# Kernel tuning notes

Hardware: AMD Instinct MI355X
Metric: run time of the kernel (lower is better)

## Reference

```python
"""Two layers of a hybrid diffusion / flow-matching backbone over latent tokens.

Inputs:
  x      (BATCH, SEQ, D_MODEL)     noisy latent tokens (flattened grid, row = t // GRID_W, col = t % GRID_W)
  c      (BATCH, D_MODEL)          per-sample conditioning vector (timestep + pooled condition)
  ctx    (BATCH, CTX_LEN, D_MODEL) context tokens (un-noised prefix, same trunk weights)
  c_ctx  (D_MODEL,)                learned constant modulation vector for context tokens
  plus all learned parameters (stacked over DEPTH).
Output:
  (BATCH, SEQ, D_MODEL) latent stream after 2 layers and a final RMSNorm.

Per layer (pre-RMSNorm, adaLN shift/scale/gate, plain residual adds):
  1. half-step SwiGLU FFN (macaron, residual weight 1/2)
  2. token mixing with parallel head groups from ONE combined input projection:
       group A: bidirectional RG-LRU (Griffin recurrent block, 8 heads x 64),
       group B: chunked spatial-gating MLP (gMLP, 4 groups x 128, chunks of 128 = 2 grid rows),
     outputs concatenated over head groups into ONE output projection
  3. half-step SwiGLU FFN (macaron, residual weight 1/2)
Context tokens use the same weights, modulated by c_ctx, and only read context; the latent
RG-LRU scans start from the final context scan state of the same direction.
"""
import jax, jax.numpy as jnp
from jax import lax

D_MODEL = 1024
BATCH = 4
SEQ = 8192
DEPTH = 2

GRID_W = 64
CTX_LEN = 256
EPS = 1e-6
D_FF = 2816
LRU_WIDTH = 512
LRU_HEADS = 8
LRU_HEAD_DIM = LRU_WIDTH // LRU_HEADS
CONV_WIDTH = 4
CONV_LEFT = 2
RG_C = 8.0
MLP_GROUPS = 4
MLP_GROUP_DIM = 128
MLP_WIDTH = MLP_GROUPS * MLP_GROUP_DIM
CHUNK = 128
ROWS_PER_CHUNK = CHUNK // GRID_W
MIX_WIDTH = LRU_WIDTH + MLP_WIDTH
IN_PROJ_WIDTH = 2 * LRU_WIDTH + 2 * MLP_WIDTH
N_MOD = 9


def rmsnorm(x, g):
    x32 = x.astype(jnp.float32)
    y = x32 * lax.rsqrt(jnp.mean(x32 * x32, axis=-1, keepdims=True) + EPS)
    return (y * g.astype(jnp.float32)).astype(x.dtype)


def layernorm(x, g):
    x32 = x.astype(jnp.float32)
    mu = jnp.mean(x32, axis=-1, keepdims=True)
    xc = x32 - mu
    y = xc * lax.rsqrt(jnp.mean(xc * xc, axis=-1, keepdims=True) + EPS)
    return (y * g.astype(jnp.float32)).astype(x.dtype)


def modulate(z, shift, scale):
    return z * (1.0 + scale) + shift


def swiglu(z, w_in, w_out):
    gate, up = jnp.split(z @ w_in, 2, axis=-1)
    return (jax.nn.silu(gate) * up) @ w_out


def short_conv(x, w, b):
    n = x.shape[1]
    xp = jnp.pad(x, ((0, 0), (CONV_LEFT, CONV_WIDTH - 1 - CONV_LEFT), (0, 0)))
    y = b
    for k in range(CONV_WIDTH):
        y = y + xp[:, k:k + n] * w[k]
    return y


def rglru_coeffs(xc, w_r, b_r, w_i, b_i, lam):
    bsz, n, _ = xc.shape
    xh = xc.reshape(bsz, n, LRU_HEADS, LRU_HEAD_DIM)
    r = jax.nn.sigmoid(jnp.einsum("bnhd,hde->bnhe", xh, w_r).reshape(bsz, n, LRU_WIDTH) + b_r)
    i = jax.nn.sigmoid(jnp.einsum("bnhd,hde->bnhe", xh, w_i).reshape(bsz, n, LRU_WIDTH) + b_i)
    log_a = (-RG_C * r * jax.nn.softplus(-lam)).astype(jnp.float32)
    a = jnp.exp(log_a)
    b = jnp.sqrt(-jnp.expm1(2.0 * log_a)) * (i * xc).astype(jnp.float32)
    return a, b


def _combine(left, right):
    a_l, b_l = left
    a_r, b_r = right
    return a_l * a_r, a_r * b_l + b_r


def linear_scan(a, b, h0, reverse):
    a_cum, h = lax.associative_scan(_combine, (a, b), reverse=reverse, axis=1)
    return h + a_cum * h0[:, None, :]


def lru_scans(xl, conv_w, conv_b, w_r, b_r, w_i, b_i, lam, h0_f, h0_b):
    xc = short_conv(xl, conv_w, conv_b)
    a_f, b_f = rglru_coeffs(xc, w_r[0], b_r[0], w_i[0], b_i[0], lam[0])
    h_f = linear_scan(a_f, b_f, h0_f, reverse=False)
    a_b, b_b = rglru_coeffs(xc, w_r[1], b_r[1], w_i[1], b_i[1], lam[1])
    h_b = linear_scan(a_b, b_b, h0_b, reverse=True)
    return h_f, h_b


def spatial_gating(u, v, norm_g, w_s, b_s, n_chunks):
    bsz = v.shape[0]
    v = layernorm(v, norm_g)
    vc = v.reshape(bsz, n_chunks, CHUNK, MLP_GROUPS, MLP_GROUP_DIM)
    z = jnp.einsum("gpq,bnqgc->bnpgc", w_s, vc) + b_s.T[None, None, :, :, None]
    return u * z.reshape(u.shape)


def mix_out(p, h_f, h_b, sgu_norm_g, sgu_w, sgu_b, w_out, n_chunks):
    gl = p[..., LRU_WIDTH:2 * LRU_WIDTH]
    u = p[..., 2 * LRU_WIDTH:2 * LRU_WIDTH + MLP_WIDTH]
    v = p[..., 2 * LRU_WIDTH + MLP_WIDTH:]
    y_lru = (h_f + h_b).astype(p.dtype) * jax.nn.gelu(gl)
    y_sgu = spatial_gating(u, v, sgu_norm_g, sgu_w, sgu_b, n_chunks)
    return jnp.concatenate([y_lru, y_sgu], axis=-1) @ w_out


def setup_inputs(seed: int = 0) -> dict:
    key = jax.random.key(seed)
    ks = jax.random.split(key, 32)
    f32 = jnp.float32

    def nrm(k, shape, s):
        return jax.random.normal(k, shape, f32) * s

    def gain(k, shape):
        return 1.0 + 0.02 * jax.random.normal(k, shape, f32)

    u = jax.random.uniform(ks[20], (DEPTH, 2, LRU_WIDTH), f32, minval=0.9, maxval=0.999)
    a0 = u ** (1.0 / RG_C)
    lru_lambda = jnp.log(a0) - jnp.log1p(-a0)

    return {
        "x": nrm(ks[0], (BATCH, SEQ, D_MODEL), 1.0),
        "c": nrm(ks[1], (BATCH, D_MODEL), 1.0),
        "ctx": nrm(ks[2], (BATCH, CTX_LEN, D_MODEL), 1.0),
        "c_ctx": nrm(ks[3], (D_MODEL,), 1.0),
        "w_ada": nrm(ks[4], (DEPTH, D_MODEL, N_MOD * D_MODEL), 0.5 * D_MODEL ** -0.5),
        "b_ada": nrm(ks[5], (DEPTH, N_MOD * D_MODEL), 0.02),
        "ffn1_norm_g": gain(ks[6], (DEPTH, D_MODEL)),
        "ffn1_w_in": nrm(ks[7], (DEPTH, D_MODEL, 2 * D_FF), D_MODEL ** -0.5),
        "ffn1_w_out": nrm(ks[8], (DEPTH, D_FF, D_MODEL), D_FF ** -0.5),
        "mix_norm_g": gain(ks[9], (DEPTH, D_MODEL)),
        "w_in_mix": nrm(ks[10], (DEPTH, D_MODEL, IN_PROJ_WIDTH), D_MODEL ** -0.5),
        "lru_conv_w": nrm(ks[11], (DEPTH, CONV_WIDTH, LRU_WIDTH), CONV_WIDTH ** -0.5),
        "lru_conv_b": nrm(ks[12], (DEPTH, LRU_WIDTH), 0.02),
        "lru_w_r": nrm(ks[13], (DEPTH, 2, LRU_HEADS, LRU_HEAD_DIM, LRU_HEAD_DIM), LRU_HEAD_DIM ** -0.5),
        "lru_b_r": nrm(ks[14], (DEPTH, 2, LRU_WIDTH), 0.02),
        "lru_w_i": nrm(ks[15], (DEPTH, 2, LRU_HEADS, LRU_HEAD_DIM, LRU_HEAD_DIM), LRU_HEAD_DIM ** -0.5),
        "lru_b_i": nrm(ks[16], (DEPTH, 2, LRU_WIDTH), 0.02),
        "lru_lambda": lru_lambda,
        "sgu_norm_g": gain(ks[17], (DEPTH, MLP_WIDTH)),
        "sgu_w": nrm(ks[18], (DEPTH, MLP_GROUPS, CHUNK, CHUNK), CHUNK ** -0.5),
        "sgu_b": nrm(ks[19], (DEPTH, MLP_GROUPS, CHUNK), 0.02),
        "w_out_mix": nrm(ks[21], (DEPTH, MIX_WIDTH, D_MODEL), MIX_WIDTH ** -0.5),
        "ffn2_norm_g": gain(ks[22], (DEPTH, D_MODEL)),
        "ffn2_w_in": nrm(ks[23], (DEPTH, D_MODEL, 2 * D_FF), D_MODEL ** -0.5),
        "ffn2_w_out": nrm(ks[24], (DEPTH, D_FF, D_MODEL), D_FF ** -0.5),
        "final_norm_g": gain(ks[25], (D_MODEL,)),
    }


def reference(x, c, ctx, c_ctx, w_ada, b_ada, ffn1_norm_g, ffn1_w_in, ffn1_w_out,
              mix_norm_g, w_in_mix, lru_conv_w, lru_conv_b, lru_w_r, lru_b_r, lru_w_i,
              lru_b_i, lru_lambda, sgu_norm_g, sgu_w, sgu_b, w_out_mix,
              ffn2_norm_g, ffn2_w_in, ffn2_w_out, final_norm_g):
    bsz, n_lat, _ = x.shape
    rows = n_lat // GRID_W
    n_chunks_lat = rows // ROWS_PER_CHUNK
    n_chunks_ctx = CTX_LEN // CHUNK
    zeros_state = jnp.zeros((bsz, LRU_WIDTH), jnp.float32)

    sc = jax.nn.silu(c)
    scc = jax.nn.silu(c_ctx)[None, :]
    h, hc = x, ctx
    for l in range(DEPTH):
        last = l == DEPTH - 1
        m = jnp.split((sc @ w_ada[l] + b_ada[l])[:, None, :], N_MOD, axis=-1)
        mc = jnp.split((scc @ w_ada[l] + b_ada[l])[:, None, :], N_MOD, axis=-1)

        h = h + 0.5 * m[2] * swiglu(modulate(rmsnorm(h, ffn1_norm_g[l]), m[0], m[1]),
                                    ffn1_w_in[l], ffn1_w_out[l])
        hc = hc + 0.5 * mc[2] * swiglu(modulate(rmsnorm(hc, ffn1_norm_g[l]), mc[0], mc[1]),
                                       ffn1_w_in[l], ffn1_w_out[l])

        lru_p = (lru_conv_w[l], lru_conv_b[l], lru_w_r[l], lru_b_r[l],
                 lru_w_i[l], lru_b_i[l], lru_lambda[l])
        zc = modulate(rmsnorm(hc, mix_norm_g[l]), mc[3], mc[4])
        if not last:
            pc = zc @ w_in_mix[l]
            hf_c, hb_c = lru_scans(pc[..., :LRU_WIDTH], *lru_p, zeros_state, zeros_state)
            hc = hc + mc[5] * mix_out(pc, hf_c, hb_c, sgu_norm_g[l], sgu_w[l], sgu_b[l],
                                      w_out_mix[l], n_chunks_ctx)
        else:
            hf_c, hb_c = lru_scans(zc @ w_in_mix[l][:, :LRU_WIDTH], *lru_p,
                                   zeros_state, zeros_state)
        z = modulate(rmsnorm(h, mix_norm_g[l]), m[3], m[4])
        p = z @ w_in_mix[l]
        hf, hb = lru_scans(p[..., :LRU_WIDTH], *lru_p, hf_c[:, -1], hb_c[:, 0])
        h = h + m[5] * mix_out(p, hf, hb, sgu_norm_g[l], sgu_w[l], sgu_b[l],
                               w_out_mix[l], n_chunks_lat)

        h = h + 0.5 * m[8] * swiglu(modulate(rmsnorm(h, ffn2_norm_g[l]), m[6], m[7]),
                                    ffn2_w_in[l], ffn2_w_out[l])
        if not last:
            hc = hc + 0.5 * mc[8] * swiglu(modulate(rmsnorm(hc, ffn2_norm_g[l]), mc[6], mc[7]),
                                           ffn2_w_in[l], ffn2_w_out[l])

    return rmsnorm(h, final_norm_g)
```

## Files before the change

### kernel.hip

```cpp
#include <hip/hip_runtime.h>
#include <hip/hip_cooperative_groups.h>
#include <cstdio>
#include <cstdint>
namespace cg = cooperative_groups;

#define LAS __attribute__((address_space(3)))
typedef unsigned short bf16_t;
typedef short bf16x8 __attribute__((ext_vector_type(8)));
typedef float f32x4 __attribute__((ext_vector_type(4)));
typedef float f32x2 __attribute__((ext_vector_type(2)));
typedef unsigned u32x4 __attribute__((ext_vector_type(4)));
typedef unsigned u32x2 __attribute__((ext_vector_type(2)));

__device__ __forceinline__ int opaque_tid() { int t = threadIdx.x; asm volatile("" : "+v"(t)); return t; }

namespace pg8 {
constexpr int BM = 256, BK = 64, HALF = 128, HTB = HALF * BK * 2, STAGE_BYTES = 8 * HTB, NXCD = 8, WGM = 4;
__host__ __device__ __forceinline__ int lds_byte(int r, int c) { const int st = (r >> 4) * 2 + (c >> 5), rr = r & 15, cc = c & 31, ob = rr * 64 + cc * 2; return st * 1024 + (ob ^ (((ob >> 9) & 1) << 5)); }
__host__ __device__ __forceinline__ void stage_rc(int b, int& R, int& C) { const int st = b / 1024, sb = b % 1024, swz = sb ^ (((sb >> 9) & 1) << 5); R = (st >> 1) * 16 + swz / 64; C = (st & 1) * 32 + (swz % 64) / 2; }
__host__ __device__ __forceinline__ int perm32(int rho) { const int n = rho >> 4, i = rho & 15; return 8 * (i >> 2) + 4 * n + (i & 3); }
struct Unit { int pm, pn, kc, ui; };
struct Gemm { const bf16_t* A; const bf16_t* Bt; int M, N, K; };

struct Order2 {
// ... 21 lines not shown
        voffA[i] = (unsigned)(R * K + C) * 2u; voffB[i] = (unsigned)(Rb * K + C) * 2u; }
    const size_t kstep = (size_t)(BK * 2);
    const size_t hstep = (size_t)HALF * K * 2;
    const size_t tstep = 2 * hstep;
    const unsigned ldsw = (unsigned)wid * 1024u;
    const int aoff = lds_byte(wr * 64 + fr, fq * 8), boff = lds_byte(wc * 32 + fr, fq * 8);
#define PG8_SA(b, h) (((b) * 2 + (h)) * HTB)
#define PG8_SB(b, h) ((4 + (b) * 2 + (h)) * HTB)
#define PG8_STAGE(bufoff, gbase, voff) do { _Pragma("unroll") for (int _i = 0; _i < 2; ++_i) \
        __builtin_amdgcn_global_load_lds((const unsigned*)((const char*)(gbase) + (voff)[_i]), (LAS unsigned*)(lds + (bufoff) + ldsw + _i * 8192), 16, 0, 0); } while (0)
#define PG8_LDA(dst, b, h) do { _Pragma("unroll") for (int m = 0; m < 4; ++m) _Pragma("unroll") for (int k = 0; k < 2; ++k) dst[m][k] = *(const LAS bf16x8*)(lds + PG8_SA(b, h) + aoff + m * 2048 + k * 1024); } while (0)
#define PG8_LDB(dst, b, h) do { _Pragma("unroll") for (int n = 0; n < 2; ++n) _Pragma("unroll") for (int k = 0; k < 2; ++k) dst[n][k] = *(const LAS bf16x8*)(lds + PG8_SB(b, h) + boff + n * 2048 + k * 1024); } while (0)
#define PG8_MMA(ai, bj, At, Bt) do { __builtin_amdgcn_s_setprio(1); _Pragma("unroll") for (int m = 0; m < 4; ++m) _Pragma("unroll") for (int n = 0; n < 2; ++n) _Pragma("unroll") for (int k = 0; k < 2; ++k) \
        acc[ai][bj][m][n] = __builtin_amdgcn_mfma_f32_16x16x32_bf16(Bt[n][k], At[m][k], acc[ai][bj][m][n], 0, 0, 0); __builtin_amdgcn_s_setprio(0); } while (0)
#define PG8_WAIT_V(n) asm volatile("s_waitcnt vmcnt(" #n ")" ::: "memory")
#define PG8_WAIT_L(n) asm volatile("s_waitcnt lgkmcnt(" #n ")" ::: "memory")
#define PG8_BAR __builtin_amdgcn_s_barrier()
#define PG8_SCHED __builtin_amdgcn_sched_barrier(0)
    Unit cur, nxt; int ui = 0;
    if (!S.next(0, cur)) return;
    f32x4 acc[2][2][4][2];
#pragma unroll
    for (int a = 0; a < 2; ++a)
#pragma unroll
        for (int b = 0; b < 2; ++b)
#pragma unroll
            for (int m = 0; m < 4; ++m)
#pragma unroll
                for (int n = 0; n < 2; ++n) acc[a][b][m][n] = (f32x4){0.f, 0.f, 0.f, 0.f};
    bf16x8 At[4][2], B0[2][2], B1[2][2];
    const char* cA = (const char*)g.A + (size_t)cur.pm * tstep + (cur.kc > 0 ? (size_t)cur.kc * nts * kstep : 0); const char* cB = (const char*)g.Bt + (size_t)cur.pn * tstep + (cur.kc > 0 ? (size_t)cur.kc * nts * kstep : 0);
    S.a_ready(cur);
    PG8_STAGE(PG8_SB(0, 0), cB, voffB); PG8_STAGE(PG8_SB(0, 1), cB + hstep, voffB); PG8_STAGE(PG8_SA(0, 0), cA, voffA); PG8_STAGE(PG8_SA(0, 1), cA + hstep, voffA);
    if (wr == 1) PG8_BAR;
    PG8_WAIT_V(2); PG8_BAR;
    PG8_STAGE(PG8_SB(1, 0), cB + kstep, voffB); PG8_STAGE(PG8_SA(1, 0), cA + kstep, voffA); PG8_STAGE(PG8_SB(1, 1), cB + hstep + kstep, voffB);
    PG8_WAIT_V(6); PG8_BAR;
    for (;;) {
        const bool has_next = S.next(ui + 1, nxt);
        const size_t nko = (has_next && nxt.kc > 0) ? (size_t)nxt.kc * nts * kstep : 0;
        const char* nA = has_next ? (const char*)g.A + (size_t)nxt.pm * tstep + nko : cA; const char* nB = has_next ? (const char*)g.Bt + (size_t)nxt.pn * tstep + nko : cB;
        const int nt = cur.kc >= 0 ? nts : ntf;
        for (int t = 0; t < nt; t += 2) {
            const bool last = (t == nt - 2);
            const char* a1 = cA + (size_t)(t + 1) * kstep;
            const char* a2 = last ? nA : cA + (size_t)(t + 2) * kstep; const char* b2 = last ? nB : cB + (size_t)(t + 2) * kstep;
            const char* a3 = a2 + kstep; const char* b3 = b2 + kstep;
            PG8_LDB(B0, 0, 0); PG8_LDB(B1, 0, 1); PG8_SCHED; PG8_LDA(At, 0, 0); PG8_STAGE(PG8_SA(1, 1), a1 + hstep, voffA);
            PG8_WAIT_V(8); PG8_WAIT_L(0); PG8_BAR; PG8_MMA(0, 0, At, B0); PG8_MMA(0, 1, At, B1); PG8_BAR; PG8_SCHED;
            PG8_LDA(At, 0, 1); PG8_STAGE(PG8_SB(0, 0), b2, voffB); PG8_STAGE(PG8_SB(0, 1), b2 + hstep, voffB); PG8_STAGE(PG8_SA(0, 0), a2, voffA);
            PG8_WAIT_V(8); PG8_WAIT_L(0); PG8_BAR; PG8_MMA(1, 0, At, B0); PG8_MMA(1, 1, At, B1); PG8_BAR; PG8_SCHED;
            PG8_LDB(B0, 1, 0); PG8_LDB(B1, 1, 1); PG8_SCHED; PG8_LDA(At, 1, 0); PG8_STAGE(PG8_SA(0, 1), a2 + hstep, voffA);
            PG8_WAIT_V(8); PG8_WAIT_L(0); PG8_BAR; PG8_MMA(0, 0, At, B0); PG8_MMA(0, 1, At, B1); PG8_BAR; PG8_SCHED;
            PG8_LDA(At, 1, 1); PG8_STAGE(PG8_SB(1, 0), b3, voffB); PG8_STAGE(PG8_SB(1, 1), b3 + hstep, voffB); PG8_STAGE(PG8_SA(1, 0), a3, voffA);
            PG8_WAIT_V(8); PG8_WAIT_L(0); PG8_BAR; PG8_MMA(1, 0, At, B0); PG8_MMA(1, 1, At, B1); PG8_BAR; PG8_SCHED;
        }
        if (wr == 0) PG8_BAR;
        E(acc, cur, wr, wc, fr, fq);
        if (!has_next) break;
#pragma unroll
        for (int a = 0; a < 2; ++a)
#pragma unroll
            for (int b = 0; b < 2; ++b)
#pragma unroll
                for (int m = 0; m < 4; ++m)
#pragma unroll
                    for (int n = 0; n < 2; ++n) acc[a][b][m][n] = (f32x4){0.f, 0.f, 0.f, 0.f};
        cur = nxt; cA = nA; cB = nB; ++ui;
        if (wr == 1) PG8_BAR;
// ... 21 lines not shown
constexpr size_t OFF_HID = OFF_Y + (size_t)MT * D * 2;
constexpr size_t OFF_W = OFF_HID + (size_t)MT * DFF * 2;
constexpr size_t LW_WIN1 = 0, LW_WOUT1 = 11534336, LW_WINM = 17301504, LW_WOUTM = 21495808, LW_WIN2 = 23592960, LW_WOUT2 = 35127296, LW_TOTAL = 40894464;
constexpr size_t OFF_WG = OFF_W + 2 * LW_TOTAL;
constexpr size_t OFF_SGW = OFF_WG + 524288;
constexpr size_t OFF_MODV = OFF_SGW + 262144;
constexpr size_t OFF_SW = OFF_MODV + 368640;
constexpr size_t OFF_RSQ = OFF_SW + 532480;
constexpr size_t OFF_VST = OFF_RSQ + (size_t)MT * 16 * 4;
constexpr size_t OFF_SUM = OFF_VST + (size_t)MT * 16 * 4;
constexpr size_t OFF_BAR = OFF_SUM + (size_t)264 * 2048 * 4;
constexpr size_t BAR_BYTES = 16384;
constexpr size_t WS_END = OFF_BAR + BAR_BYTES;
constexpr int RSTD_OFF = 131072 + 16;
constexpr int VEC_OFF = RSTD_OFF + 12 * 256 * 4;
constexpr int LDS_BYTES = VEC_OFF + 12288;

struct Params { const float* in[26]; float* out; unsigned char* ws; };
enum { I_X = 0, I_C, I_CTX, I_CCTX, I_WADA, I_BADA, I_G1, I_W1IN, I_W1OUT, I_GMIX, I_WINM, I_CONVW, I_CONVB, I_WR, I_BR, I_WI, I_BI, I_LAM, I_SGN, I_SGW, I_SGB, I_WOUTM, I_G2, I_W2IN, I_W2OUT, I_GF };

__device__ __forceinline__ unsigned pk2(float lo, float hi) { unsigned r; asm("v_cvt_pk_bf16_f32 %0, %1, %2" : "=v"(r) : "v"(lo), "v"(hi)); return r; }
__device__ __forceinline__ float bflo(unsigned w) { return __uint_as_float(w << 16); }
__device__ __forceinline__ float bfhi(unsigned w) { return __uint_as_float(w & 0xffff0000u); }
__device__ __forceinline__ float sigmoidf_(float v) { return __builtin_amdgcn_rcpf(1.0f + __expf(-v)); }

__device__ __forceinline__ void rows_rstd(const LAS float* tab, int ui, int rl0, float (&rstd)[2][4]) {
#pragma unroll
    for (int ai = 0; ai < 2; ++ai)
#pragma unroll
        for (int m = 0; m < 4; ++m) rstd[ai][m] = tab[ui * 256 + rl0 + ai * 128 + m * 16];
}
template <int MODE, class Sched> __device__ __forceinline__ void fill_tabs(LAS unsigned char* lds, const Sched& S, const float* rsq, const float* v0, const float* v1) {
    const int tid = opaque_tid(); LAS float* tab = (LAS float*)(lds + RSTD_OFF); LAS float* vec = (LAS float*)(lds + VEC_OFF);
    for (int i = 0; i < 12; ++i) { pg8::Unit u; if (!S.next(i, u)) break;
        const int s = u.pm < 128 ? (u.pm >> 5) : 4;
        if (MODE != 2) {
            if (tid < 256) { const float* p = rsq + ((size_t)u.pm * 256 + tid) * 16; float t = 0.f;
#pragma unroll
                for (int j = 0; j < 4; ++j) { const f32x4 v = *(const f32x4*)(p + 4 * j); t += (v.x + v.y) + (v.z + v.w); }
                tab[i * 256 + tid] = rsqrtf(t * (1.0f / 1024.0f) + EPS); }
            else { const int t = tid - 256;
                vec[i * 256 + t] = MODE == 1 ? v0[s * 13312 + (t < 128 ? u.pn * 128 + t : 2816 + u.pn * 128 + (t - 128))] : v0[s * 13312 + u.pn * 256 + t]; }
        } else if (u.kc < 0 && i < 6) {
            vec[i * 512 + tid] = tid < 256 ? v0[s * 9216 + u.pn * 256 + tid] : (v1 ? v1[s * 9216 + u.pn * 256 + tid - 256] : 0.f);
        }
    }
    __syncthreads();
}
struct EpiSwiglu {
    static constexpr bool PERM = true;
    const LAS float* rtab; const LAS float* vtab; bf16_t* hid;
    __device__ __forceinline__ void operator()(const f32x4 (&acc)[2][2][4][2], const pg8::Unit& u, int wr, int wc, int fr_, int fq_) const {
        int fr = fr_, fq = fq_; asm volatile("" : "+v"(fr), "+v"(fq));
        const int s = u.pm < 128 ? (u.pm >> 5) : 4;
        const int row0 = u.pm * 256 + wr * 64 + fr, jc = u.pn * 128 + wc * 32 + fq * 8;
        const LAS float* swp = vtab + u.ui * 256 + wc * 32 + fq * 8;
        const f32x4 g0 = *(const LAS f32x4*)swp, g1 = *(const LAS f32x4*)(swp + 4), u0 = *(const LAS f32x4*)(swp + 128), u1 = *(const LAS f32x4*)(swp + 132);
        float rs[2][4]; rows_rstd(rtab, u.ui, wr * 64 + fr, rs);
#pragma unroll
        for (int ai = 0; ai < 2; ++ai)
#pragma unroll
            for (int m = 0; m < 4; ++m) {
                const int row = row0 + ai * 128 + m * 16; const float rstd = rs[ai][m];
                f32x4 g[2], up[2], e[2];
                g[0] = acc[ai][0][m][0] * rstd + g0; g[1] = acc[ai][0][m][1] * rstd + g1; up[0] = acc[ai][1][m][0] * rstd + u0; up[1] = acc[ai][1][m][1] * rstd + u1;
#pragma unroll
                for (int h = 0; h < 2; ++h) { const f32x4 t = g[h] * -1.4426950408889634f;
                    e[h] = (f32x4){__builtin_amdgcn_exp2f(t.x), __builtin_amdgcn_exp2f(t.y), __builtin_amdgcn_exp2f(t.z), __builtin_amdgcn_exp2f(t.w)}; }
#pragma unroll
                for (int h = 0; h < 2; ++h) { const f32x4 d = e[h] + 1.0f;
                    e[h] = (f32x4){__builtin_amdgcn_rcpf(d.x), __builtin_amdgcn_rcpf(d.y), __builtin_amdgcn_rcpf(d.z), __builtin_amdgcn_rcpf(d.w)}; }
#pragma unroll
                for (int h = 0; h < 2; ++h) g[h] = (g[h] * up[h]) * e[h];
                u32x4 w; w.x = pk2(g[0].x, g[0].y); w.y = pk2(g[0].z, g[0].w); w.z = pk2(g[1].x, g[1].y); w.w = pk2(g[1].z, g[1].w);
                *(u32x4*)(hid + (size_t)row * DFF + jc) = w;
            }
    }
};
// ... 392 lines not shown
#pragma unroll
            for (int eb = 0; eb < 4; ++eb) {
                const int c = eb * 16 + fr;
                float s = car[(0 * 9 + it) * 64 + c];
#pragma unroll
                for (int v = 0; v < 7; ++v) { const f32x2 cv = wcomp[(0 * 8 + v) * 64 + c]; if (v < w) s = cv.x * s + cv.y; }
                s = Ae[0][eb] * s + Be[0][eb];
                float hf[4];
#pragma unroll
                for (int j = 0; j < 4; ++j) { s = ca[0][eb][j] * s + cbv[0][eb][j]; hf[j] = s; }
                s = car[(1 * 9 + it) * 64 + c];
#pragma unroll
                for (int v = 7; v > 0; --v) { const f32x2 cv = wcomp[(1 * 8 + v) * 64 + c]; if (v > w) s = cv.x * s + cv.y; }
                s = Ae[1][eb] * s + Be[1][eb];
#pragma unroll
                for (int j = 3; j >= 0; --j) { s = ca[1][eb][j] * s + cbv[1][eb][j]; hf[j] += s; }
#pragma unroll
                for (int j = 0; j < 4; ++j) {
                    const int q = 16 * w + 4 * fq + j;
                    const float g = bflo((unsigned)*(const LAS bf16_t*)(lds + SC_GL_OFF + q * 128 + c * 2));
                    const float ge = g * sigmoidf_(1.5957691216f * (g + 0.044715f * g * g * g));
                    *(LAS bf16_t*)(lds + SC_XC_OFF + q * 128 + c * 2) = (bf16_t)(pk2(hf[j] * ge, 0.f) & 0xffffu);
                }
            }
            __syncthreads();
            bf16_t* yb = (bf16_t*)(P.ws + OFF_Y);
#pragma unroll
            for (int i = 0; i < 2; ++i) { const int idx = tid + 512 * i, r = idx >> 3, pc = idx & 7;
                *(u32x4*)(yb + (size_t)(row0 + r) * D + h * 64 + pc * 8) = *(const LAS u32x4*)(lds + SC_XC_OFF + r * 128 + pc * 16); }
        }
    }
}
constexpr int ST_OFF = 0, VT_OFF = 1024;
__device__ __forceinline__ void sgu_item(const Params& P, int l, int tix, int g, LAS unsigned char* lds) {
    const int tid = opaque_tid(), w = __builtin_amdgcn_readfirstlane(tid >> 6), lane = tid & 63, fr = lane & 15, fq = lane >> 4;
    int row0, pos0, L, b; tile_info(tix, row0, pos0, L, b);
    const bf16_t* pb = (const bf16_t*)(P.ws + OFF_HID); bf16_t* yb = (bf16_t*)(P.ws + OFF_Y);
    LAS f32x2* stat = (LAS f32x2*)(lds + ST_OFF);
    __syncthreads();
    if (tid < 128) { const float* vp = (const float*)(P.ws + OFF_VST) + (size_t)(row0 + tid) * 16; float sm = 0.f, sq = 0.f;
#pragma unroll
        for (int i = 0; i < 4; ++i) { const f32x4 t = *(const f32x4*)(vp + 4 * i); sm += t.x + t.z; sq += t.y + t.w; }
        const float mean = sm * (1.0f / 512.0f), var = fmaxf(sq * (1.0f / 512.0f) - mean * mean, 0.f);
        stat[tid] = (f32x2){mean, rsqrtf(var + EPS)}; }
    __syncthreads();
    { const int qp = lane; const f32x2 s0 = stat[2 * qp], s1 = stat[2 * qp + 1];
#pragma unroll
      for (int it = 0; it < 2; ++it) { const int c0 = (w + 8 * it) * 8;
          const u32x4 r0 = *(const u32x4*)(pb + (size_t)(row0 + 2 * qp) * 2048 + 1536 + g * 128 + c0), r1 = *(const u32x4*)(pb + (size_t)(row0 + 2 * qp + 1) * 2048 + 1536 + g * 128 + c0);
          const float* gp = P.in[I_SGN] + l * 512 + g * 128 + c0; const f32x4 g0 = *(const f32x4*)gp, g1 = *(const f32x4*)(gp + 4);
          const float gn[8] = {g0.x, g0.y, g0.z, g0.w, g1.x, g1.y, g1.z, g1.w};
          const unsigned a[4] = {r0.x, r0.y, r0.z, r0.w}, bb[4] = {r1.x, r1.y, r1.z, r1.w};
#pragma unroll
          for (int i = 0; i < 4; ++i) {
              const float e0 = (bflo(a[i]) - s0.x) * s0.y * gn[2 * i], e1 = (bflo(bb[i]) - s1.x) * s1.y * gn[2 * i];
              const float o0 = (bfhi(a[i]) - s0.x) * s0.y * gn[2 * i + 1], o1 = (bfhi(bb[i]) - s1.x) * s1.y * gn[2 * i + 1];
              *(LAS unsigned*)(lds + VT_OFF + (c0 + 2 * i) * 272 + qp * 4) = pk2(e0, e1);
              *(LAS unsigned*)(lds + VT_OFF + (c0 + 2 * i + 1) * 272 + qp * 4) = pk2(o0, o1); } } }
    __syncthreads();
    const bf16_t* sgw = (const bf16_t*)(P.ws + OFF_SGW) + ((size_t)(l * 4 + g) * 128 + 16 * w + fr) * 128;
    bf16x8 bfr[4];
#pragma unroll
    for (int ks = 0; ks < 4; ++ks) bfr[ks] = *(const bf16x8*)(sgw + ks * 32 + fq * 8);
    const float bs = P.in[I_SGB][(l * 4 + g) * 128 + 16 * w + fr];
    const size_t prow = (size_t)(row0 + 16 * w + fr);
#pragma unroll
    for (int cb = 0; cb < 8; ++cb) {
        f32x4 acc = (f32x4){0.f, 0.f, 0.f, 0.f};
#pragma unroll
        for (int ks = 0; ks < 4; ++ks) { const bf16x8 a = *(const LAS bf16x8*)(lds + VT_OFF + (cb * 16 + fr) * 272 + (ks * 32 + fq * 8) * 2);
            acc = __builtin_amdgcn_mfma_f32_16x16x32_bf16(a, bfr[ks], acc, 0, 0, 0); }
        const int cc = g * 128 + cb * 16 + fq * 4;
        const u32x2 uu = *(const u32x2*)(pb + prow * 2048 + 1024 + cc);
        u32x2 o; o.x = pk2(bflo(uu.x) * (acc[0] + bs), bfhi(uu.x) * (acc[1] + bs)); o.y = pk2(bflo(uu.y) * (acc[2] + bs), bfhi(uu.y) * (acc[3] + bs));
        *(u32x2*)(yb + prow * D + 512 + cc) = o;
    }
}


#define XB_TMO      128
#define XB_XCNT(j)  (256  + 64 * (j))
#define XB_XSUB(j)  (1280 + 64 * (j))
#define XB_XGEN(j)  (2304 + 64 * (j))
#define XB_TOP      3328
#define XB_TOPGEN   3392
#define XCD_BAR_WORDS 3456
#define XB_SPIN_CAP (1u << 18)
__device__ __forceinline__ unsigned xb_ld(unsigned* p)              { return __hip_atomic_load(p, __ATOMIC_RELAXED, __HIP_MEMORY_SCOPE_AGENT); }
__device__ __forceinline__ unsigned xb_add(unsigned* p, unsigned v) { return __hip_atomic_fetch_add(p, v, __ATOMIC_RELAXED, __HIP_MEMORY_SCOPE_AGENT); }
__device__ __forceinline__ unsigned xb_xcc_id() { return (unsigned)__builtin_amdgcn_s_getreg((3 << 11) | 20) & 0xFu; }
#define XB_SPIN(cond, bar) do { unsigned _sp = 0; while (cond) { __builtin_amdgcn_s_sleep(1); \
    if ((++_sp & 255u) == 0u) { if (xb_ld(&(bar)[XB_TMO])) break; if (_sp > XB_SPIN_CAP) { atomicAdd(&(bar)[XB_TMO], 1u); break; } } } } while (0)
struct XcdBarrier { unsigned* bar; unsigned x; volatile LAS unsigned* st; };
__device__ __forceinline__ XcdBarrier xcd_barrier_post(unsigned* bar, volatile LAS unsigned* st) {
    XcdBarrier b; b.bar = bar; b.x = xb_xcc_id(); b.st = st;
    if (threadIdx.x == 0) (void)xb_add(&bar[XB_XCNT(b.x)], 1u);
    return b;
}
__device__ __forceinline__ void xcd_barrier_complete(unsigned* bar, unsigned x, unsigned& nloc, unsigned& nx) {
    const unsigned G = gridDim.x * gridDim.y * gridDim.z;
    unsigned sum, cnt, mine, sp = 0u;
    for (;;) {
        sum = 0u; cnt = 0u; mine = 0u;
#pragma unroll
        for (unsigned j = 0; j < 16; ++j) { const unsigned c = xb_ld(&bar[XB_XCNT(j)]); sum += c; cnt += (c > 0u) ? 1u : 0u; mine = (j == x) ? c : mine; }
        if (sum == G) break;
        __builtin_amdgcn_s_sleep(1);
        if ((++sp & 255u) == 0u) { if (xb_ld(&bar[XB_TMO])) break; if (sp > XB_SPIN_CAP) { atomicAdd(&bar[XB_TMO], 1u); break; } }
    }
    nloc = mine > 0u ? mine : 1u; nx = cnt > 0u ? cnt : 1u;
}
// ... 6 lines not shown
        unsigned nloc = b.st[0], nx = b.st[1];
        if (nloc == 0u) { xcd_barrier_complete(bar, b.x, nloc, nx); b.st[0] = nloc; b.st[1] = nx; }
        const unsigned old = xb_add(&bar[XB_XSUB(b.x)], 1u);
        const unsigned gen = old / nloc;
        if (old + 1u == (gen + 1u) * nloc) {
            __builtin_amdgcn_fence(__ATOMIC_RELEASE, "agent");
            asm volatile("s_waitcnt vmcnt(0)" ::: "memory");
            const unsigned og = xb_add(&bar[XB_TOP], 1u);
            const unsigned tg = og / nx;
            if (og + 1u == (tg + 1u) * nx) xb_add(&bar[XB_TOPGEN], 1u);
            else XB_SPIN(xb_ld(&bar[XB_TOPGEN]) == tg, bar);
            __builtin_amdgcn_fence(__ATOMIC_ACQUIRE, "agent");
            xb_add(&bar[XB_XGEN(b.x)], 1u);
            asm volatile("s_waitcnt vmcnt(0)" ::: "memory");
        } else {
            XB_SPIN(xb_ld(&bar[XB_XGEN(b.x)]) == gen, bar);
            __builtin_amdgcn_fence(__ATOMIC_ACQUIRE, "agent");
            asm volatile("s_waitcnt vmcnt(0)" ::: "memory");
        }
    }
    __syncthreads();
}

__global__ void __launch_bounds__(512) fwd_mega(Params P) {
    extern __shared__ __attribute__((aligned(16))) unsigned char lds_raw[];
    LAS unsigned char* lds = (LAS unsigned char*)lds_raw;
    cg::grid_group grid = cg::this_grid();
    const int G = gridDim.x, c = blockIdx.x, tid = threadIdx.x;
    if (P.ws == nullptr) grid.sync();
    volatile LAS unsigned* xst = (volatile LAS unsigned*)(lds + 131072);
    if (tid == 0) { xst[0] = 0u; xst[1] = 0u; xst[2] = 0u; xst[3] = 0u; }
    __syncthreads();
    const XcdBarrier xb = xcd_barrier_post((unsigned*)(P.ws + OFF_BAR), xst);
    for (int it = c; it < (G == 256 ? 144 : 288); it += G) adaln_item(P, it, lds);
    { const int tw = opaque_tid(), wv = tw >> 6, ln = tw & 63; LAS float* scr = (LAS float*)(lds + 32768 + wv * 8448);
      for (int it = c * 8 + wv; it < 19968; it += G * 8) transpose_item(P, it, scr, ln); }
    { bf16_t* wg = (bf16_t*)(P.ws + OFF_WG);
      for (int i = c * 512 + tid; i < 262144; i += G * 512) { const int d = i & 63, e = (i >> 6) & 63, h = (i >> 12) & 7, gate = (i >> 15) & 1, dir = (i >> 16) & 1, l = i >> 17;
          const float* src = gate ? P.in[I_WI] : P.in[I_WR]; wg[i] = (bf16_t)(pk2(src[((size_t)((l * 2 + dir) * 8 + h) * 64 + d) * 64 + e] * -1.4426950408889634f, 0.f) & 0xffffu); }
      bf16_t* sg = (bf16_t*)(P.ws + OFF_SGW);
      for (int i = c * 512 + tid; i < 131072; i += G * 512) sg[i] = (bf16_t)(pk2(P.in[I_SGW][i], 0.f) & 0xffffu); }
    xcd_barrier(xb);
    for (int it = c; it < (G == 256 ? 208 : 416); it += G) shiftw_item(P, it, lds);
    { const int tw = opaque_tid(), wv = tw >> 6, ln = tw & 63;
      for (int row = c * 8 + wv; row < MT; row += 2 * G * 8) prep_item2(P, row, row + G * 8, row + G * 8 < MT, ln); }
    xcd_barrier(xb);
    bf16_t* AP = (bf16_t*)(P.ws + OFF_AP); bf16_t* YB = (bf16_t*)(P.ws + OFF_Y); bf16_t* HID = (bf16_t*)(P.ws + OFF_HID);
    float* RSQ = (float*)(P.ws + OFF_RSQ); float* VST = (float*)(P.ws + OFF_VST);
    const float* MODV = (const float*)(P.ws + OFF_MODV); const float* SW = (const float*)(P.ws + OFF_SW);
#pragma unroll 1
    for (int ph = 0; ph < 16; ++ph) {
        const int l = ph >> 3, st = ph & 7; const bool lastl = l == 1;
        const unsigned char* WL = P.ws + OFF_W + (size_t)l * LW_TOTAL;
        if (st == 0 || st == 6) {
            EpiSwiglu E; E.rtab = (const LAS float*)(lds + RSTD_OFF); E.vtab = (const LAS float*)(lds + VEC_OFF); E.hid = HID;
            const float* sWp = SW + (size_t)l * 5 * 13312 + (st == 0 ? 0 : 7680);
            pg8::Gemm g{AP, (const bf16_t*)(WL + (st == 0 ? LW_WIN1 : LW_WIN2)), MT, 5632, 1024};
            pg8::Order2 S; S.init(22, (st == 6 && lastl) ? 0 : 22, G, c);
            fill_tabs<1>(lds, S, RSQ, sWp, nullptr);
            pg8::gemm_phase<EpiSwiglu, pg8::Order2>(lds, g, S, E);
            if (G == 256 && ph == 0 && c >= 88 && c - 88 < 144) adaln_item(P, 144 + c - 88, lds);
        } else if (st == 1 || st == 5 || st == 7) {
            EpiResid E; E.hb = (bf16_t*)(P.ws + OFF_HB);
            const int cg_ = st == 1 ? 2 : (st == 5 ? 5 : 8);
            E.gate = MODV + (size_t)(l * 5) * 9216 + cg_ * 1024;
            E.gsn = st == 1 ? MODV + (size_t)(l * 5) * 9216 + 4 * 1024 : (st == 5 ? MODV + (size_t)(l * 5) * 9216 + 7 * 1024 : (lastl ? (const float*)nullptr : MODV + (size_t)(5) * 9216 + 1 * 1024));
            E.ap = AP; E.rsq = RSQ;
            pg8::Gemm g{st == 5 ? YB : HID, (const bf16_t*)(WL + (st == 1 ? LW_WOUT1 : (st == 5 ? LW_WOUTM : LW_WOUT2))), MT, 1024, st == 5 ? 1024 : 2816};
            const int cpn = (st != 1 && lastl) ? 0 : 4; const int ks = (st != 5 && cpn) ? 11 : 1;
            E.part = (float*)(P.ws + OFF_Y);
            pg8::Order2 S; S.init(4, cpn, G, c, ks);
            E.vtab = (const LAS float*)(lds + VEC_OFF);
            fill_tabs<2>(lds, S, nullptr, E.gate, E.gsn);
            pg8::gemm_phase<EpiResid, pg8::Order2>(lds, g, S, E);
            if (ks > 1) {
                xcd_barrier(xb);
                const int tw = opaque_tid(), wv = tw >> 6, ln = tw & 63;
                for (int r = c * 8 + wv; r < NCTX; r += G * 8) ctx_fix_row(P, r, ln, ks, E.part, E.gate, E.gsn);
            }
        } else if (st == 2) {
            EpiInproj E; E.rtab = (const LAS float*)(lds + RSTD_OFF); E.vtab = (const LAS float*)(lds + VEC_OFF); E.p = HID; E.vst = VST;
            const float* sWp = SW + (size_t)l * 5 * 13312 + 5632;
            pg8::Gemm g{AP, (const bf16_t*)(WL + LW_WINM), MT, 2048, 1024};
            pg8::Order2 S; S.init(8, lastl ? 2 : 8, G, c);
            fill_tabs<3>(lds, S, RSQ, sWp, nullptr);
            pg8::gemm_phase<EpiInproj, pg8::Order2>(lds, g, S, E);
            if (G == 256 && ph == 2 && c >= 32 && c - 32 < 208) shiftw_item(P, 208 + c - 32, lds);
        } else if (st == 3) {
            for (int wgI = c; wgI < 256; wgI += G) scan_group(P, l, wgI, false, true, lds);
            const int nsgu = lastl ? 1024 : 1056;
            for (int it = c; it < nsgu; it += G) sgu_item(P, l, it >> 2, it & 3, lds);
        } else {
            for (int wgI = c; wgI < 256; wgI += G) scan_group(P, l, wgI, true, !lastl, lds);
        }
        xcd_barrier(xb);
    }
    for (int it = c; it < NLAT / 16; it += G) final_item(P, it);
}

extern "C" void kernel_launch(void* const* d_in, const int* in_sizes, int n_in, void* d_out, int out_size, void* d_ws, size_t ws_size, hipStream_t stream) {
    static int grid = 0;
    if (!grid) {
        if (n_in != 26 || ws_size < WS_END + COEF_TAIL_ITEMS * COEF_ITEM) { fprintf(stderr, "kernel_launch: unexpected n_in %d / ws_size %zu (need %zu)\n", n_in, ws_size, (size_t)WS_END); grid = -1; return; }
        int dev = 0, cus = 0, per_cu = 0;
        (void)hipGetDevice(&dev);
        (void)hipDeviceGetAttribute(&cus, hipDeviceAttributeMultiprocessorCount, dev);
        (void)hipFuncSetAttribute((const void*)fwd_mega, hipFuncAttributeMaxDynamicSharedMemorySize, LDS_BYTES);
        (void)hipOccupancyMaxActiveBlocksPerMultiprocessor(&per_cu, (const void*)fwd_mega, 512, LDS_BYTES);
        if (per_cu < 1) { fprintf(stderr, "kernel_launch: occupancy query says %d blocks per CU\n", per_cu); per_cu = 1; }
        grid = cus;
    }
    if (grid < 0) return;
    if (hipMemsetAsync((char*)d_ws + OFF_BAR, 0, BAR_BYTES, stream) != hipSuccess) { fprintf(stderr, "kernel_launch: memset of the barrier words failed\n"); return; }
    Params p{};
    for (int i = 0; i < 26; ++i) p.in[i] = (const float*)d_in[i];
    p.out = (float*)d_out; p.ws = (unsigned char*)d_ws;
    void* args[] = {&p};
    hipError_t e = hipLaunchCooperativeKernel((const void*)fwd_mega, dim3(grid), dim3(512), args, LDS_BYTES, stream);
    if (e != hipSuccess) fprintf(stderr, "cooperative launch failed: %s (grid %d)\n", hipGetErrorString(e), grid);
}
```

Before: 3.178 ms.

## Software-pipeline SGU items with register prefetch and un-defer setup work

Restructures the spatial-gating MLP phase into a per-block loop that prefetches the next item's row statistics, gate/value inputs and multiplier values into registers while the current item runs its MFMA and store. The norm statistics are now computed per lane instead of through a shared-memory stats pass, which drops one barrier per item. It also moves the deferred adaLN and shift-weight setup items, previously hidden inside later GEMM phases, back into the prologue. The prefetch adds register pressure, and the prologue now does more work before the first barrier.

After: 3.166 ms. Within noise of the previous version (-0.4%).

```diff
diff --git a/kernel.hip b/kernel.hip
--- a/kernel.hip
+++ b/kernel.hip
@@ -637,51 +637,78 @@
     }
 }
 constexpr int ST_OFF = 0, VT_OFF = 1024;
-__device__ __forceinline__ void sgu_item(const Params& P, int l, int tix, int g, LAS unsigned char* lds) {
+struct SguPre { f32x4 st[2][4]; u32x4 rv[2][2]; u32x2 uu[8]; };
+__device__ __forceinline__ void sgu_prefetch(SguPre& R, const Params& P, int tix, int g, int w, int lane) {
+    const int fr = lane & 15, fq = lane >> 4, qp = lane;
+    int row0, pos0, L, b; tile_info(tix, row0, pos0, L, b);
+    const bf16_t* pb = (const bf16_t*)(P.ws + OFF_HID);
+#pragma unroll
+    for (int q = 0; q < 2; ++q) { const float* vp = (const float*)(P.ws + OFF_VST) + (size_t)(row0 + 2 * qp + q) * 16;
+#pragma unroll
+        for (int i = 0; i < 4; ++i) R.st[q][i] = *(const f32x4*)(vp + 4 * i); }
+#pragma unroll
+    for (int it = 0; it < 2; ++it) { const int c0 = (w + 8 * it) * 8;
+        R.rv[it][0] = *(const u32x4*)(pb + (size_t)(row0 + 2 * qp) * 2048 + 1536 + g * 128 + c0); R.rv[it][1] = *(const u32x4*)(pb + (size_t)(row0 + 2 * qp + 1) * 2048 + 1536 + g * 128 + c0); }
+    const size_t prow = (size_t)(row0 + 16 * w + fr);
+#pragma unroll
+    for (int cb = 0; cb < 8; ++cb) R.uu[cb] = *(const u32x2*)(pb + prow * 2048 + 1024 + g * 128 + cb * 16 + fq * 4);
+}
+__device__ __forceinline__ void sgu_group(const Params& P, int l, int it0, int step, int nit, LAS unsigned char* lds) {
     const int tid = opaque_tid(), w = __builtin_amdgcn_readfirstlane(tid >> 6), lane = tid & 63, fr = lane & 15, fq = lane >> 4;
-    int row0, pos0, L, b; tile_info(tix, row0, pos0, L, b);
-    const bf16_t* pb = (const bf16_t*)(P.ws + OFF_HID); bf16_t* yb = (bf16_t*)(P.ws + OFF_Y);
-    LAS f32x2* stat = (LAS f32x2*)(lds + ST_OFF);
-    __syncthreads();
-    if (tid < 128) { const float* vp = (const float*)(P.ws + OFF_VST) + (size_t)(row0 + tid) * 16; float sm = 0.f, sq = 0.f;
-#pragma unroll
-        for (int i = 0; i < 4; ++i) { const f32x4 t = *(const f32x4*)(vp + 4 * i); sm += t.x + t.z; sq += t.y + t.w; }
-        const float mean = sm * (1.0f / 512.0f), var = fmaxf(sq * (1.0f / 512.0f) - mean * mean, 0.f);
-        stat[tid] = (f32x2){mean, rsqrtf(var + EPS)}; }
-    __syncthreads();
-    { const int qp = lane; const f32x2 s0 = stat[2 * qp], s1 = stat[2 * qp + 1];
-#pragma unroll
-      for (int it = 0; it < 2; ++it) { const int c0 = (w + 8 * it) * 8;
-          const u32x4 r0 = *(const u32x4*)(pb + (size_t)(row0 + 2 * qp) * 2048 + 1536 + g * 128 + c0), r1 = *(const u32x4*)(pb + (size_t)(row0 + 2 * qp + 1) * 2048 + 1536 + g * 128 + c0);
-          const float* gp = P.in[I_SGN] + l * 512 + g * 128 + c0; const f32x4 g0 = *(const f32x4*)gp, g1 = *(const f32x4*)(gp + 4);
-          const float gn[8] = {g0.x, g0.y, g0.z, g0.w, g1.x, g1.y, g1.z, g1.w};
-          const unsigned a[4] = {r0.x, r0.y, r0.z, r0.w}, bb[4] = {r1.x, r1.y, r1.z, r1.w};
-#pragma unroll
-          for (int i = 0; i < 4; ++i) {
-              const float e0 = (bflo(a[i]) - s0.x) * s0.y * gn[2 * i], e1 = (bflo(bb[i]) - s1.x) * s1.y * gn[2 * i];
-              const float o0 = (bfhi(a[i]) - s0.x) * s0.y * gn[2 * i + 1], o1 = (bfhi(bb[i]) - s1.x) * s1.y * gn[2 * i + 1];
-              *(LAS unsigned*)(lds + VT_OFF + (c0 + 2 * i) * 272 + qp * 4) = pk2(e0, e1);
-              *(LAS unsigned*)(lds + VT_OFF + (c0 + 2 * i + 1) * 272 + qp * 4) = pk2(o0, o1); } } }
-    __syncthreads();
-    const bf16_t* sgw = (const bf16_t*)(P.ws + OFF_SGW) + ((size_t)(l * 4 + g) * 128 + 16 * w + fr) * 128;
-    bf16x8 bfr[4];
-#pragma unroll
-    for (int ks = 0; ks < 4; ++ks) bfr[ks] = *(const bf16x8*)(sgw + ks * 32 + fq * 8);
-    const float bs = P.in[I_SGB][(l * 4 + g) * 128 + 16 * w + fr];
-    const size_t prow = (size_t)(row0 + 16 * w + fr);
-#pragma unroll
-    for (int cb = 0; cb < 8; ++cb) {
-        f32x4 acc = (f32x4){0.f, 0.f, 0.f, 0.f};
-#pragma unroll
-        for (int ks = 0; ks < 4; ++ks) { const bf16x8 a = *(const LAS bf16x8*)(lds + VT_OFF + (cb * 16 + fr) * 272 + (ks * 32 + fq * 8) * 2);
-            acc = __builtin_amdgcn_mfma_f32_16x16x32_bf16(a, bfr[ks], acc, 0, 0, 0); }
-        const int cc = g * 128 + cb * 16 + fq * 4;
-        const u32x2 uu = *(const u32x2*)(pb + prow * 2048 + 1024 + cc);
-        u32x2 o; o.x = pk2(bflo(uu.x) * (acc[0] + bs), bfhi(uu.x) * (acc[1] + bs)); o.y = pk2(bflo(uu.y) * (acc[2] + bs), bfhi(uu.y) * (acc[3] + bs));
-        *(u32x2*)(yb + prow * D + 512 + cc) = o;
-    }
-}
-
+    if (it0 >= nit) return;
+    bf16_t* yb = (bf16_t*)(P.ws + OFF_Y);
+    SguPre R; sgu_prefetch(R, P, it0 >> 2, it0 & 3, w, lane);
+#pragma unroll 1
+    for (int it = it0; it < nit; it += step) {
+        const int tix = it >> 2, g = it & 3, qp = lane;
+        int row0, pos0, L, b; tile_info(tix, row0, pos0, L, b);
+        const bf16_t* sgw = (const bf16_t*)(P.ws + OFF_SGW) + ((size_t)(l * 4 + g) * 128 + 16 * w + fr) * 128;
+        bf16x8 bfr[4];
+#pragma unroll
+        for (int ks = 0; ks < 4; ++ks) bfr[ks] = *(const bf16x8*)(sgw + ks * 32 + fq * 8);
+        const float bs = P.in[I_SGB][(l * 4 + g) * 128 + 16 * w + fr];
+        f32x4 gv[2][2];
+#pragma unroll
+        for (int k = 0; k < 2; ++k) { const float* gp = P.in[I_SGN] + l * 512 + g * 128 + (w + 8 * k) * 8; gv[k][0] = *(const f32x4*)gp; gv[k][1] = *(const f32x4*)(gp + 4); }
+        __syncthreads();
+        f32x2 sv[2];
+#pragma unroll
+        for (int q = 0; q < 2; ++q) { float sm = 0.f, sq = 0.f;
+#pragma unroll
+            for (int i = 0; i < 4; ++i) { sm += R.st[q][i].x + R.st[q][i].z; sq += R.st[q][i].y + R.st[q][i].w; }
+            const float mean = sm * (1.0f / 512.0f), var = fmaxf(sq * (1.0f / 512.0f) - mean * mean, 0.f);
+            sv[q] = (f32x2){mean, rsqrtf(var + EPS)}; }
+        { const f32x2 s0 = sv[0], s1 = sv[1];
+#pragma unroll
+          for (int k = 0; k < 2; ++k) { const int c0 = (w + 8 * k) * 8;
+              const u32x4 r0 = R.rv[k][0], r1 = R.rv[k][1]; const f32x4 g0 = gv[k][0], g1 = gv[k][1];
+              const float gn[8] = {g0.x, g0.y, g0.z, g0.w, g1.x, g1.y, g1.z, g1.w};
+              const unsigned a[4] = {r0.x, r0.y, r0.z, r0.w}, bb[4] = {r1.x, r1.y, r1.z, r1.w};
+#pragma unroll
+              for (int i = 0; i < 4; ++i) {
+                  const float e0 = (bflo(a[i]) - s0.x) * s0.y * gn[2 * i], e1 = (bflo(bb[i]) - s1.x) * s1.y * gn[2 * i];
+                  const float o0 = (bfhi(a[i]) - s0.x) * s0.y * gn[2 * i + 1], o1 = (bfhi(bb[i]) - s1.x) * s1.y * gn[2 * i + 1];
+                  *(LAS unsigned*)(lds + VT_OFF + (c0 + 2 * i) * 272 + qp * 4) = pk2(e0, e1);
+                  *(LAS unsigned*)(lds + VT_OFF + (c0 + 2 * i + 1) * 272 + qp * 4) = pk2(o0, o1); } } }
+        u32x2 uu8[8];
+#pragma unroll
+        for (int cb = 0; cb < 8; ++cb) uu8[cb] = R.uu[cb];
+        if (it + step < nit) sgu_prefetch(R, P, (it + step) >> 2, (it + step) & 3, w, lane);
+        __syncthreads();
+        const size_t prow = (size_t)(row0 + 16 * w + fr);
+#pragma unroll
+        for (int cb = 0; cb < 8; ++cb) {
+            f32x4 acc = (f32x4){0.f, 0.f, 0.f, 0.f};
+#pragma unroll
+            for (int ks = 0; ks < 4; ++ks) { const bf16x8 a = *(const LAS bf16x8*)(lds + VT_OFF + (cb * 16 + fr) * 272 + (ks * 32 + fq * 8) * 2);
+                acc = __builtin_amdgcn_mfma_f32_16x16x32_bf16(a, bfr[ks], acc, 0, 0, 0); }
+            const int cc = g * 128 + cb * 16 + fq * 4;
+            const u32x2 uu = uu8[cb];
+            u32x2 o; o.x = pk2(bflo(uu.x) * (acc[0] + bs), bfhi(uu.x) * (acc[1] + bs)); o.y = pk2(bflo(uu.y) * (acc[2] + bs), bfhi(uu.y) * (acc[3] + bs));
+            *(u32x2*)(yb + prow * D + 512 + cc) = o;
+        }
+    }
+}
 
 #define XB_TMO      128
 #define XB_XCNT(j)  (256  + 64 * (j))
@@ -754,7 +781,7 @@
     if (tid == 0) { xst[0] = 0u; xst[1] = 0u; xst[2] = 0u; xst[3] = 0u; }
     __syncthreads();
     const XcdBarrier xb = xcd_barrier_post((unsigned*)(P.ws + OFF_BAR), xst);
-    for (int it = c; it < (G == 256 ? 144 : 288); it += G) adaln_item(P, it, lds);
+    for (int it = c; it < 288; it += G) adaln_item(P, it, lds);
     { const int tw = opaque_tid(), wv = tw >> 6, ln = tw & 63; LAS float* scr = (LAS float*)(lds + 32768 + wv * 8448);
       for (int it = c * 8 + wv; it < 19968; it += G * 8) transpose_item(P, it, scr, ln); }
     { bf16_t* wg = (bf16_t*)(P.ws + OFF_WG);
@@ -763,7 +790,7 @@
       bf16_t* sg = (bf16_t*)(P.ws + OFF_SGW);
       for (int i = c * 512 + tid; i < 131072; i += G * 512) sg[i] = (bf16_t)(pk2(P.in[I_SGW][i], 0.f) & 0xffffu); }
     xcd_barrier(xb);
-    for (int it = c; it < (G == 256 ? 208 : 416); it += G) shiftw_item(P, it, lds);
+    for (int it = c; it < 416; it += G) shiftw_item(P, it, lds);
     { const int tw = opaque_tid(), wv = tw >> 6, ln = tw & 63;
       for (int row = c * 8 + wv; row < MT; row += 2 * G * 8) prep_item2(P, row, row + G * 8, row + G * 8 < MT, ln); }
     xcd_barrier(xb);
@@ -781,7 +808,6 @@
             pg8::Order2 S; S.init(22, (st == 6 && lastl) ? 0 : 22, G, c);
             fill_tabs<1>(lds, S, RSQ, sWp, nullptr);
             pg8::gemm_phase<EpiSwiglu, pg8::Order2>(lds, g, S, E);
-            if (G == 256 && ph == 0 && c >= 88 && c - 88 < 144) adaln_item(P, 144 + c - 88, lds);
         } else if (st == 1 || st == 5 || st == 7) {
             EpiResid E; E.hb = (bf16_t*)(P.ws + OFF_HB);
             const int cg_ = st == 1 ? 2 : (st == 5 ? 5 : 8);
@@ -807,11 +833,10 @@
             pg8::Order2 S; S.init(8, lastl ? 2 : 8, G, c);
             fill_tabs<3>(lds, S, RSQ, sWp, nullptr);
             pg8::gemm_phase<EpiInproj, pg8::Order2>(lds, g, S, E);
-            if (G == 256 && ph == 2 && c >= 32 && c - 32 < 208) shiftw_item(P, 208 + c - 32, lds);
         } else if (st == 3) {
             for (int wgI = c; wgI < 256; wgI += G) scan_group(P, l, wgI, false, true, lds);
             const int nsgu = lastl ? 1024 : 1056;
-            for (int it = c; it < nsgu; it += G) sgu_item(P, l, it >> 2, it & 3, lds);
+            sgu_group(P, l, c, G, nsgu, lds);
         } else {
             for (int wgI = c; wgI < 256; wgI += G) scan_group(P, l, wgI, true, !lastl, lds);
         }
```

## Batch table loads, issue both prologue stages upfront, un-defer adaLN/shift work

Applied to the files above, without the earlier changes.

The GEMM prologue now issues the second k-stage loads before the first barrier instead of after waiting for stage 0, deepening the initial prefetch. fill_tabs is restructured so each thread issues all of its global loads for up to 12 units first and reduces them afterwards, replacing a serial per-unit loop. The adaLN and shift-weight items that were deferred into the tails of GEMM phases 0 and 2 now all run in the prologue, which removes the overlap trick but simplifies tail balance. The added registers in fill_tabs could raise pressure, and the prologue grows longer.

Result: no change. 3.156 ms (-0.7%).

```diff
diff --git a/kernel.hip b/kernel.hip
--- a/kernel.hip
+++ b/kernel.hip
@@ -77,9 +77,9 @@
     const char* cA = (const char*)g.A + (size_t)cur.pm * tstep + (cur.kc > 0 ? (size_t)cur.kc * nts * kstep : 0); const char* cB = (const char*)g.Bt + (size_t)cur.pn * tstep + (cur.kc > 0 ? (size_t)cur.kc * nts * kstep : 0);
     S.a_ready(cur);
     PG8_STAGE(PG8_SB(0, 0), cB, voffB); PG8_STAGE(PG8_SB(0, 1), cB + hstep, voffB); PG8_STAGE(PG8_SA(0, 0), cA, voffA); PG8_STAGE(PG8_SA(0, 1), cA + hstep, voffA);
+    PG8_STAGE(PG8_SB(1, 0), cB + kstep, voffB); PG8_STAGE(PG8_SA(1, 0), cA + kstep, voffA); PG8_STAGE(PG8_SB(1, 1), cB + hstep + kstep, voffB);
     if (wr == 1) PG8_BAR;
-    PG8_WAIT_V(2); PG8_BAR;
-    PG8_STAGE(PG8_SB(1, 0), cB + kstep, voffB); PG8_STAGE(PG8_SA(1, 0), cA + kstep, voffA); PG8_STAGE(PG8_SB(1, 1), cB + hstep + kstep, voffB);
+    PG8_WAIT_V(8); PG8_BAR;
     PG8_WAIT_V(6); PG8_BAR;
     for (;;) {
         const bool has_next = S.next(ui + 1, nxt);
@@ -167,18 +167,28 @@
 }
 template <int MODE, class Sched> __device__ __forceinline__ void fill_tabs(LAS unsigned char* lds, const Sched& S, const float* rsq, const float* v0, const float* v1) {
     const int tid = opaque_tid(); LAS float* tab = (LAS float*)(lds + RSTD_OFF); LAS float* vec = (LAS float*)(lds + VEC_OFF);
-    for (int i = 0; i < 12; ++i) { pg8::Unit u; if (!S.next(i, u)) break;
-        const int s = u.pm < 128 ? (u.pm >> 5) : 4;
-        if (MODE != 2) {
-            if (tid < 256) { const float* p = rsq + ((size_t)u.pm * 256 + tid) * 16; float t = 0.f;
-#pragma unroll
-                for (int j = 0; j < 4; ++j) { const f32x4 v = *(const f32x4*)(p + 4 * j); t += (v.x + v.y) + (v.z + v.w); }
-                tab[i * 256 + tid] = rsqrtf(t * (1.0f / 1024.0f) + EPS); }
-            else { const int t = tid - 256;
-                vec[i * 256 + t] = MODE == 1 ? v0[s * 13312 + (t < 128 ? u.pn * 128 + t : 2816 + u.pn * 128 + (t - 128))] : v0[s * 13312 + u.pn * 256 + t]; }
-        } else if (u.kc < 0 && i < 6) {
-            vec[i * 512 + tid] = tid < 256 ? v0[s * 9216 + u.pn * 256 + tid] : (v1 ? v1[s * 9216 + u.pn * 256 + tid - 256] : 0.f);
-        }
+    if (MODE != 2) {
+        f32x4 rv[6][4]; float vv[6]; bool ok[6];
+#pragma unroll
+        for (int k = 0; k < 6; ++k) { const int pair = tid + 512 * k, i = pair >> 8, row = pair & 255; pg8::Unit u; ok[k] = S.next(i, u);
+            const int pm = ok[k] ? u.pm : 0, pn = ok[k] ? u.pn : 0, s = pm < 128 ? (pm >> 5) : 4;
+            const float* p = rsq + ((size_t)pm * 256 + row) * 16;
+#pragma unroll
+            for (int j = 0; j < 4; ++j) rv[k][j] = *(const f32x4*)(p + 4 * j);
+            vv[k] = MODE == 1 ? v0[s * 13312 + (row < 128 ? pn * 128 + row : 2816 + pn * 128 + (row - 128))] : v0[s * 13312 + pn * 256 + row]; }
+#pragma unroll
+        for (int k = 0; k < 6; ++k) { const int pair = tid + 512 * k; float t = 0.f;
+#pragma unroll
+            for (int j = 0; j < 4; ++j) t += (rv[k][j].x + rv[k][j].y) + (rv[k][j].z + rv[k][j].w);
+            if (ok[k]) { tab[pair] = rsqrtf(t * (1.0f / 1024.0f) + EPS); vec[pair] = vv[k]; } }
+    } else {
+        float vv[6]; bool ok[6];
+#pragma unroll
+        for (int k = 0; k < 6; ++k) { pg8::Unit u; ok[k] = S.next(k, u) && u.kc < 0;
+            const int pm = ok[k] ? u.pm : 0, pn = ok[k] ? u.pn : 0, s = pm < 128 ? (pm >> 5) : 4;
+            vv[k] = tid < 256 ? v0[s * 9216 + pn * 256 + tid] : (v1 ? v1[s * 9216 + pn * 256 + tid - 256] : 0.f); }
+#pragma unroll
+        for (int k = 0; k < 6; ++k) if (ok[k]) vec[k * 512 + tid] = vv[k];
     }
     __syncthreads();
 }
@@ -754,7 +764,7 @@
     if (tid == 0) { xst[0] = 0u; xst[1] = 0u; xst[2] = 0u; xst[3] = 0u; }
     __syncthreads();
     const XcdBarrier xb = xcd_barrier_post((unsigned*)(P.ws + OFF_BAR), xst);
-    for (int it = c; it < (G == 256 ? 144 : 288); it += G) adaln_item(P, it, lds);
+    for (int it = c; it < 288; it += G) adaln_item(P, it, lds);
     { const int tw = opaque_tid(), wv = tw >> 6, ln = tw & 63; LAS float* scr = (LAS float*)(lds + 32768 + wv * 8448);
       for (int it = c * 8 + wv; it < 19968; it += G * 8) transpose_item(P, it, scr, ln); }
     { bf16_t* wg = (bf16_t*)(P.ws + OFF_WG);
@@ -763,7 +773,7 @@
       bf16_t* sg = (bf16_t*)(P.ws + OFF_SGW);
       for (int i = c * 512 + tid; i < 131072; i += G * 512) sg[i] = (bf16_t)(pk2(P.in[I_SGW][i], 0.f) & 0xffffu); }
     xcd_barrier(xb);
-    for (int it = c; it < (G == 256 ? 208 : 416); it += G) shiftw_item(P, it, lds);
+    for (int it = c; it < 416; it += G) shiftw_item(P, it, lds);
     { const int tw = opaque_tid(), wv = tw >> 6, ln = tw & 63;
       for (int row = c * 8 + wv; row < MT; row += 2 * G * 8) prep_item2(P, row, row + G * 8, row + G * 8 < MT, ln); }
     xcd_barrier(xb);
@@ -781,7 +791,6 @@
             pg8::Order2 S; S.init(22, (st == 6 && lastl) ? 0 : 22, G, c);
             fill_tabs<1>(lds, S, RSQ, sWp, nullptr);
             pg8::gemm_phase<EpiSwiglu, pg8::Order2>(lds, g, S, E);
-            if (G == 256 && ph == 0 && c >= 88 && c - 88 < 144) adaln_item(P, 144 + c - 88, lds);
         } else if (st == 1 || st == 5 || st == 7) {
             EpiResid E; E.hb = (bf16_t*)(P.ws + OFF_HB);
             const int cg_ = st == 1 ? 2 : (st == 5 ? 5 : 8);
@@ -807,7 +816,6 @@
             pg8::Order2 S; S.init(8, lastl ? 2 : 8, G, c);
             fill_tabs<3>(lds, S, RSQ, sWp, nullptr);
             pg8::gemm_phase<EpiInproj, pg8::Order2>(lds, g, S, E);
-            if (G == 256 && ph == 2 && c >= 32 && c - 32 < 208) shiftw_item(P, 208 + c - 32, lds);
         } else if (st == 3) {
             for (int wgI = c; wgI < 256; wgI += G) scan_group(P, l, wgI, false, true, lds);
             const int nsgu = lastl ? 1024 : 1056;
```
